# Kernel tuning notes

Measured on AMD Instinct MI355X. Metric: run time of the kernel, lower is better.

## Reference

```python
"""Two-layer hybrid decoder trunk (YOCO-style dual path).

Layer 0 (self path): block-diagonal S5 state-space mixer, Mamba-style widened with a SiLU gate.
Shared K/V: computed once from the residual stream after the last S5 layer (keys, values, forget gates).
Layer 1 (cross path): forgetting attention (FoX) whose queries come from the layer, K/V/forget gates shared.
Every sub-layer: adaLN (shift/scale/gate from conditioning c) around a pre-RMSNorm.

Inputs : x (BATCH, SEQ, D_MODEL) float32, c (BATCH, D_MODEL) float32, plus parameters.
Output : (BATCH, SEQ, D_MODEL).
"""
import math
import jax
import jax.numpy as jnp
from jax import lax

D_MODEL = 1024
BATCH = 8
SEQ = 2048
DEPTH = 2

N_A_LAYERS = DEPTH // 2
N_B_LAYERS = DEPTH - N_A_LAYERS
SSM_WIDTH = D_MODEL
GROUP = 16
N_GROUPS = SSM_WIDTH // GROUP
STATE = 64
DT_MIN = 1e-3
DT_MAX = 1e-1
N_HEADS = 16
HEAD_DIM = D_MODEL // N_HEADS
ATTN_WIDTH = N_HEADS * HEAD_DIM
Q_BLOCK = 128
EPS = 1e-6


def _rms(x, g):
    xf = x.astype(jnp.float32)
    y = xf * lax.rsqrt(jnp.mean(xf * xf, axis=-1, keepdims=True) + EPS)
    return (y * g.astype(jnp.float32)).astype(x.dtype)


def _modulation(c, w, b, n):
    m = jax.nn.silu(c) @ w + b
    return jnp.split(m[:, None, :], n, axis=-1)


def _cplx_combine(e1, e2):
    a1r, a1i, b1r, b1i = e1
    a2r, a2i, b2r, b2i = e2
    ar = a1r * a2r - a1i * a2i
    ai = a1r * a2i + a1i * a2r
    br = a2r * b1r - a2i * b1i + b2r
    bi = a2r * b1i + a2i * b1r + b2i
    return (ar, ai, br, bi)


def _s5_mixer(h, w_in, log_dt, A_re, A_im, B_re, B_im, C_re, C_im, D, w_glu, b_glu, w_out):
    bsz, L, _ = h.shape
    u, z = jnp.split(h @ w_in, 2, axis=-1)
    f32 = jnp.float32
    dt = jnp.exp(log_dt.astype(f32))[:, None]
    ar, ai = A_re.astype(f32), A_im.astype(f32)
    mag = jnp.exp(ar * dt)
    abar_r, abar_i = mag * jnp.cos(ai * dt), mag * jnp.sin(ai * dt)
    den = ar * ar + ai * ai
    nr = abar_r - 1.0
    coef_r = (nr * ar + abar_i * ai) / den
    coef_i = (abar_i * ar - nr * ai) / den
    br, bi = B_re.astype(f32), B_im.astype(f32)
    bb_r = coef_r[..., None] * br - coef_i[..., None] * bi
    bb_i = coef_r[..., None] * bi + coef_i[..., None] * br
    ug = u.astype(f32).reshape(bsz, L, N_GROUPS, GROUP)
    bu_r = jnp.einsum('blgc,gpc->blgp', ug, bb_r)
    bu_i = jnp.einsum('blgc,gpc->blgp', ug, bb_i)
    a_r = jnp.broadcast_to(abar_r[None, None], (1, L, N_GROUPS, STATE))
    a_i = jnp.broadcast_to(abar_i[None, None], (1, L, N_GROUPS, STATE))
    _, _, s_r, s_i = lax.associative_scan(_cplx_combine, (a_r, a_i, bu_r, bu_i), axis=1)
    y = (jnp.einsum('blgp,gcp->blgc', s_r, C_re.astype(f32))
         - jnp.einsum('blgp,gcp->blgc', s_i, C_im.astype(f32)))
    y = y.reshape(bsz, L, SSM_WIDTH) + D.astype(f32) * u.astype(f32)
    y = jax.nn.gelu(y)
    y = y * jax.nn.sigmoid(y @ w_glu.astype(f32) + b_glu.astype(f32))
    y = y * jax.nn.silu(z.astype(f32))
    return y.astype(h.dtype) @ w_out


def _head_rms(t, g):
    tf = t.astype(jnp.float32)
    return tf * lax.rsqrt(jnp.mean(tf * tf, axis=-1, keepdims=True) + EPS) * g.astype(jnp.float32)


def _shared_kv(x, c, g, mod_w, mod_b, kv_w, f_bias, k_norm_g):
    bsz, L, _ = x.shape
    shift, scale = _modulation(c, mod_w, mod_b, 2)
    h = _rms(x, g) * (1.0 + scale) + shift
    kvf = h @ kv_w
    k = kvf[..., :ATTN_WIDTH].reshape(bsz, L, N_HEADS, HEAD_DIM)
    v = kvf[..., ATTN_WIDTH:2 * ATTN_WIDTH].reshape(bsz, L, N_HEADS, HEAD_DIM)
    f_logit = kvf[..., 2 * ATTN_WIDTH:].astype(jnp.float32) + f_bias.astype(jnp.float32)
    k = _head_rms(k, k_norm_g)
    F = jnp.cumsum(jax.nn.log_sigmoid(f_logit), axis=1)
    return k, v, F


def _fox_mixer(h, k, v, F, w_in, q_norm_g, w_out):
    bsz, L, _ = h.shape
    nblk = L // Q_BLOCK
    q, z = jnp.split(h @ w_in, 2, axis=-1)
    q = _head_rms(q.reshape(bsz, L, N_HEADS, HEAD_DIM), q_norm_g) * (HEAD_DIM ** -0.5)
    qb = q.reshape(bsz, nblk, Q_BLOCK, N_HEADS, HEAD_DIM).transpose(1, 0, 3, 2, 4)
    fq = F.reshape(bsz, nblk, Q_BLOCK, N_HEADS).transpose(1, 0, 3, 2)
    kt = k.transpose(0, 2, 1, 3)
    vt = v.astype(jnp.float32).transpose(0, 2, 1, 3)
    fk = F.transpose(0, 2, 1)
    kpos = jnp.arange(L)

    def one_block(args):
        qi, fqi, i = args
        s = jnp.einsum('bhqd,bhkd->bhqk', qi, kt)
        s = s + fqi[..., None] - fk[:, :, None, :]
        qpos = i * Q_BLOCK + jnp.arange(Q_BLOCK)
        s = jnp.where(kpos[None, :] <= qpos[:, None], s, -jnp.inf)
        p = jax.nn.softmax(s, axis=-1)
        return jnp.einsum('bhqk,bhkd->bhqd', p, vt)

    o = lax.map(one_block, (qb, fq, jnp.arange(nblk)))
    o = o.transpose(1, 0, 3, 2, 4).reshape(bsz, L, ATTN_WIDTH)
    o = o * jax.nn.silu(z.astype(jnp.float32))
    return o.astype(h.dtype) @ w_out


def setup_inputs(seed: int = 0) -> dict:
    key = jax.random.key(seed)
    ks = iter(jax.random.split(key, 40))
    f32 = jnp.float32

    def nrm(shape, scale):
        return scale * jax.random.normal(next(ks), shape, f32)

    D, E, G, P, NA, NB = D_MODEL, SSM_WIDTH, N_GROUPS, STATE, N_A_LAYERS, N_B_LAYERS
    AW, H = ATTN_WIDTH, N_HEADS
    inp = {}
    inp['x'] = nrm((BATCH, SEQ, D), 1.0)
    inp['c'] = nrm((BATCH, D), 1.0)
    inp['a_norm_g'] = 1.0 + nrm((NA, D), 0.02)
    inp['a_mod_w'] = nrm((NA, D, 3 * D), 0.5 * D ** -0.5)
    inp['a_mod_b'] = nrm((NA, 3 * D), 0.02)
    inp['a_w_in'] = nrm((NA, D, 2 * E), D ** -0.5)
    inp['a_log_dt'] = jax.random.uniform(next(ks), (NA, G), f32, math.log(DT_MIN), math.log(DT_MAX))
    inp['a_A_re'] = -0.5 + nrm((NA, G, P), 0.01)
    inp['a_A_im'] = math.pi * jnp.broadcast_to(jnp.arange(P, dtype=f32), (NA, G, P)) + nrm((NA, G, P), 0.01)
    inp['a_B_re'] = nrm((NA, G, P, GROUP), (2 * GROUP) ** -0.5)
    inp['a_B_im'] = nrm((NA, G, P, GROUP), (2 * GROUP) ** -0.5)
    inp['a_C_re'] = nrm((NA, G, GROUP, P), 0.5)
    inp['a_C_im'] = nrm((NA, G, GROUP, P), 0.5)
    inp['a_D'] = nrm((NA, E), 1.0)
    inp['a_w_glu'] = nrm((NA, E, E), E ** -0.5)
    inp['a_b_glu'] = nrm((NA, E), 0.02)
    inp['a_w_out'] = nrm((NA, E, D), E ** -0.5)
    inp['kv_norm_g'] = 1.0 + nrm((D,), 0.02)
    inp['kv_mod_w'] = nrm((D, 2 * D), 0.5 * D ** -0.5)
    inp['kv_mod_b'] = nrm((2 * D,), 0.02)
    inp['kv_w'] = nrm((D, 2 * AW + H), D ** -0.5)
    inp['kv_f_bias'] = jax.random.uniform(next(ks), (H,), f32, 1.0, 4.0)
    inp['k_norm_g'] = 1.0 + nrm((HEAD_DIM,), 0.02)
    inp['b_norm_g'] = 1.0 + nrm((NB, D), 0.02)
    inp['b_mod_w'] = nrm((NB, D, 3 * D), 0.5 * D ** -0.5)
    inp['b_mod_b'] = nrm((NB, 3 * D), 0.02)
    inp['b_w_in'] = nrm((NB, D, 2 * AW), D ** -0.5)
    inp['q_norm_g'] = 1.0 + nrm((NB, HEAD_DIM), 0.02)
    inp['b_w_out'] = nrm((NB, AW, D), AW ** -0.5)
    return inp


def reference(x, c, a_norm_g, a_mod_w, a_mod_b, a_w_in, a_log_dt, a_A_re, a_A_im,
              a_B_re, a_B_im, a_C_re, a_C_im, a_D, a_w_glu, a_b_glu, a_w_out,
              kv_norm_g, kv_mod_w, kv_mod_b, kv_w, kv_f_bias, k_norm_g,
              b_norm_g, b_mod_w, b_mod_b, b_w_in, q_norm_g, b_w_out):
    k = v = F = None
    for layer in range(DEPTH):
        if layer < N_A_LAYERS:
            i = layer
            shift, scale, gate = _modulation(c, a_mod_w[i], a_mod_b[i], 3)
            h = _rms(x, a_norm_g[i]) * (1.0 + scale) + shift
            y = _s5_mixer(h, a_w_in[i], a_log_dt[i], a_A_re[i], a_A_im[i], a_B_re[i], a_B_im[i],
                          a_C_re[i], a_C_im[i], a_D[i], a_w_glu[i], a_b_glu[i], a_w_out[i])
            x = x + gate * y
        else:
            if layer == N_A_LAYERS:
                k, v, F = _shared_kv(x, c, kv_norm_g, kv_mod_w, kv_mod_b, kv_w, kv_f_bias, k_norm_g)
            j = layer - N_A_LAYERS
            shift, scale, gate = _modulation(c, b_mod_w[j], b_mod_b[j], 3)
            h = _rms(x, b_norm_g[j]) * (1.0 + scale) + shift
            y = _fox_mixer(h, k, v, F, b_w_in[j], q_norm_g[j], b_w_out[j])
            x = x + gate * y
    return x
```

## Files before the change

kernel.hip:

```cpp
#include <hip/hip_runtime.h>
#include <hip/hip_cooperative_groups.h>
#include <cstdio>
#include <cstdint>
namespace cg = cooperative_groups;
namespace pg8 {
#define PG8_LAS __attribute__((address_space(3)))
typedef unsigned short bf16_t;
typedef short bf16x8 __attribute__((ext_vector_type(8)));
typedef float f32x4 __attribute__((ext_vector_type(4)));
typedef unsigned u32x4 __attribute__((ext_vector_type(4)));
constexpr int BM = 256, BK = 64, HALF = 128, HTB = HALF * BK * 2  , STAGE_BYTES = 8 * HTB, NXCD = 8, WGM = 8;

__host__ __device__ __forceinline__ int lds_byte(int r, int c) { const int st = (r >> 4) * 2 + (c >> 5), rr = r & 15, cc = c & 31, ob = rr * 64 + cc * 2; return st * 1024 + (ob ^ (((ob >> 9) & 1) << 5)); }
__host__ __device__ __forceinline__ void stage_rc(int b, int& R, int& C) { const int st = b / 1024, sb = b % 1024, swz = sb ^ (((sb >> 9) & 1) << 5); R = (st >> 1) * 16 + swz / 64; C = (st & 1) * 32 + (swz % 64) / 2; }
__host__ __device__ __forceinline__ int perm32(int rho) { const int n = rho >> 4, i = rho & 15; return 8 * (i >> 2) + 4 * n + (i & 3); }

struct Unit { int pm, pn; };
struct Gemm { const bf16_t* A; const bf16_t* Bt; int M, N, K; };

struct StaticOrder {
    int nM, nN, nwg, G, c;
    __host__ __device__ void init(int M, int N, int G_, int c_) { nM = M / BM; nN = N / BM; nwg = nM * nN; G = G_; c = c_; }
    __host__ __device__ bool next(int i, Unit& u) const {
        const long L = (long)i * G + c; if (L >= nwg) return false;
// ... 466 lines not shown
  asm volatile("s_waitcnt lgkmcnt(0)\n\ts_barrier":::"memory");
  #undef DMA_K
  #undef DMA_V
  #undef CMASK
  #undef START
  #undef RESC
  #undef ROT
  #undef BIAS
}
constexpr int ATTN_LDS_BYTES=LDS_BYTES;
struct AttnTensors { const bf16* Q; const bf16* K; const bf16* V; bf16* O; const bf16* SZ; const float* LF; };
template<int THRL=8> __device__ __forceinline__ void attn_phase(char*lds,const AttnTensors&T,int vcu,int G){
  #pragma unroll 1
  for(int task=vcu;task<BATCH*NHEAD*2;task+=G){
    int tid=threadIdx.x; asm volatile("":"+v"(tid)); const int lane=tid&63,wid=tid>>6;
    const int bh=task>>1,s=task&1,b=bh/NHEAD,h=bh%NHEAD;
    { __attribute__((address_space(3))) float* Fs=(__attribute__((address_space(3))) float*)((lds_cptr)lds+LDS_FS);
      __attribute__((address_space(3))) float* WT=(__attribute__((address_space(3))) float*)((lds_cptr)lds+LDS_SCAN);
      const float* lf=T.LF+((long)b*SEQ+4*tid)*NHEAD+h;
      const float v0=lf[0],v1=lf[NHEAD],v2=lf[2*NHEAD],v3=lf[3*NHEAD];
      const float p1=v0+v1,p2=p1+v2,p3=p2+v3; float x=p3;
      #pragma unroll
      for(int off=1;off<64;off<<=1){const float y=__shfl_up(x,off); if(lane>=off)x+=y;}
      if(lane==63)WT[wid]=x;
      __syncthreads();
      float offs=0.f;
      #pragma unroll
      for(int w=0;w<NW;++w){const float tv=WT[w]; if(w<wid)offs+=tv;}
      const float ex=x-p3+offs; const float L2E=1.4426950408889634f;
      f32x4v o4; o4[0]=(ex+v0)*L2E; o4[1]=(ex+p1)*L2E; o4[2]=(ex+p2)*L2E; o4[3]=(ex+p3)*L2E;
      *(__attribute__((address_space(3))) f32x4v*)(Fs+4*tid)=o4;
      __syncthreads(); }
    #pragma unroll 1
    for(int i=0;i<4;++i){ const int qb=(i==0)?7-s:(i==1)?s:(i==2)?4+s:3-s;
      attn_unit<THRL>(b,h,qb,T.Q,T.K,T.V,T.O,T.SZ,lds); }
  }
}
#undef SBAR
#undef WAIT_BAR
}
#define GAS __attribute__((address_space(1)))
#define LAS __attribute__((address_space(3)))
typedef unsigned short bf16u;
typedef unsigned v4u __attribute__((ext_vector_type(4)));
typedef float f32x4 __attribute__((ext_vector_type(4)));
typedef float f32x16 __attribute__((ext_vector_type(16)));
typedef short bf16x8 __attribute__((ext_vector_type(8)));
#define LDS_WAIT() asm volatile("s_waitcnt lgkmcnt(0)" ::: "memory")

constexpr int NWAVES = 8;
constexpr int BATCH = 8, SEQ = 2048, D = 1024, M = BATCH * SEQ, NG = 64, NST = 64, NH = 16;
constexpr float EPS = 1e-6f;
constexpr float C2 = 0.125f * 1.4426950408889634f;

constexpr size_t MiB = 1u << 20;
constexpr size_t WS_W_IN_A = 0 * MiB, WS_W_GLU = 4 * MiB, WS_W_OUT_A = 6 * MiB, WS_W_KV = 8 * MiB, WS_W_IN_B = 12 * MiB, WS_W_OUT_B = 16 * MiB;
constexpr size_t WS_W_F = 18 * MiB;
constexpr size_t WS_MODP = 220 * MiB;
constexpr size_t WS_GATE = 21 * MiB;
constexpr size_t WS_ABAR = 21 * MiB + 128 * 1024, WS_AL = WS_ABAR + 32 * 1024, WS_BFRAG = WS_AL + 32 * 1024, WS_CFRAG = WS_BFRAG + 256 * 1024;
constexpr size_t WS_CTL = 21 * MiB + 768 * 1024, CTL_ZERO_BYTES = 16384;
constexpr size_t WS_E = 22 * MiB;
constexpr size_t WS_UZ = 24 * MiB;
constexpr size_t WS_K = 24 * MiB, WS_V = 56 * MiB;
constexpr size_t WS_R2 = 88 * MiB;
constexpr size_t WS_R3 = 120 * MiB;
constexpr size_t WS_QO = 152 * MiB, WS_SZ = 184 * MiB;
constexpr size_t WS_LF = 216 * MiB;
constexpr size_t WS_END = 224 * MiB;
constexpr int LDS_BYTES = 147456;

__device__ __forceinline__ unsigned f2bf(float f) { unsigned u = __builtin_bit_cast(unsigned, f); return (u + 0x7fffu + ((u >> 16) & 1u)) >> 16; }
__device__ __forceinline__ unsigned pk2(float lo, float hi) { return f2bf(lo) | (f2bf(hi) << 16); }
__device__ __forceinline__ float wave_sum(float v) {
#pragma unroll
    for (int o = 1; o < 64; o <<= 1) v += __shfl_xor(v, o);
    return v;
}
__host__ __device__ __forceinline__ int phys_row(int n) { const int q = n & 255; return (n - q) + 128 * ((q >> 5) & 1) + 32 * (q >> 6) + (q & 31); }

struct Args { const float* in[29]; float* out; unsigned char* ws; };

__device__ __forceinline__ void p0_transpose_item(const float* W, int ldw, int K, int N, bf16u* WT, LAS float* scr, int item, int lane) {
    const int nblk = N / 32, kb = item / nblk, nb = item % nblk, k0 = 64 * kb, n0 = 32 * nb;
#pragma unroll 8
    for (int i = 0; i < 32; ++i) { const int kk = 2 * i + (lane >> 5); scr[kk * 33 + (lane & 31)] = W[(size_t)(k0 + kk) * ldw + n0 + (lane & 31)]; }
    LDS_WAIT(); asm volatile("" ::: "memory");
    const int c = lane & 7; const int pr0 = phys_row(n0);
#pragma unroll
    for (int j = 0; j < 4; ++j) { const int n = (lane >> 3) + 8 * j; const LAS float* s = scr + (8 * c) * 33 + n;
        v4u o; o.x = pk2(s[0 * 33], s[1 * 33]); o.y = pk2(s[2 * 33], s[3 * 33]); o.z = pk2(s[4 * 33], s[5 * 33]); o.w = pk2(s[6 * 33], s[7 * 33]);
        *(v4u*)(WT + (size_t)(pr0 + n) * K + k0 + 8 * c) = o; }
    LDS_WAIT(); asm volatile("" ::: "memory");
}

__device__ __forceinline__ void sincos_d(double x, double& s, double& c) {
    const double kq = rint(x * 0.63661977236758134308), r = fma(-kq, 1.57079632679489661923, x) - kq * 6.123233995736766e-17, r2 = r * r;
    double sp = -7.6471637318198165e-13; sp = fma(sp, r2, 1.6059043836821613e-10); sp = fma(sp, r2, -2.5052108385441720e-08); sp = fma(sp, r2, 2.7557319223985893e-06);
    sp = fma(sp, r2, -1.9841269841269841e-04); sp = fma(sp, r2, 8.3333333333333332e-03); sp = fma(sp, r2, -1.6666666666666666e-01); sp = fma(sp * r2, r, r);
    double cp = 4.7794773323873853e-14; cp = fma(cp, r2, -1.1470745597729725e-11); cp = fma(cp, r2, 2.0876756987868100e-09); cp = fma(cp, r2, -2.7557319223985888e-07);
    cp = fma(cp, r2, 2.4801587301587302e-05); cp = fma(cp, r2, -1.3888888888888889e-03); cp = fma(cp, r2, 4.1666666666666664e-02); cp = fma(cp, r2, -0.5); cp = fma(cp, r2, 1.0);
    const int q = ((int)kq) & 3;
    s = (q == 0) ? sp : (q == 1) ? cp : (q == 2) ? -sp : -cp;
    c = (q == 0) ? cp : (q == 1) ? -sp : (q == 2) ? -cp : sp;
}

#define XB_TMO      128
#define XB_XCNT(j)  (256  + 64 * (j))
#define XB_XSUB(j)  (1280 + 64 * (j))
#define XB_XGEN(j)  (2304 + 64 * (j))
#define XB_TOP      3328
#define XB_TOPGEN   3392
#define XCD_BAR_WORDS 3456
#define XB_SPIN_CAP (1u << 18)

__device__ __forceinline__ unsigned xb_ld(unsigned* p)              { return __hip_atomic_load(p, __ATOMIC_RELAXED, __HIP_MEMORY_SCOPE_AGENT); }
__device__ __forceinline__ unsigned xb_add(unsigned* p, unsigned v) { return __hip_atomic_fetch_add(p, v, __ATOMIC_RELAXED, __HIP_MEMORY_SCOPE_AGENT); }
__device__ __forceinline__ unsigned xb_xcc_id() { return (unsigned)__builtin_amdgcn_s_getreg((3 << 11) | 20) & 0xFu; }
#define XB_SPIN(cond, bar) do { unsigned _sp = 0; while (cond) { __builtin_amdgcn_s_sleep(1); \
    if ((++_sp & 255u) == 0u) { if (xb_ld(&(bar)[XB_TMO])) break; if (_sp > XB_SPIN_CAP) { atomicAdd(&(bar)[XB_TMO], 1u); break; } } } } while (0)

struct XcdBarrier {
    unsigned* bar; unsigned x;
    volatile LAS unsigned* st;
};

__device__ __forceinline__ XcdBarrier xcd_barrier_post(unsigned* bar, volatile LAS unsigned* st) {
    XcdBarrier b; b.bar = bar; b.x = xb_xcc_id(); b.st = st;
    if (threadIdx.x == 0) st[2] = xb_add(&bar[XB_XCNT(b.x)], 1u);
    return b;
}
__device__ __forceinline__ void xcd_barrier_complete(unsigned* bar, unsigned x, unsigned& nloc, unsigned& nx) {
    const unsigned G = gridDim.x * gridDim.y * gridDim.z;
    unsigned sum, cnt, mine, sp = 0u;
    for (;;) {
        sum = 0u; cnt = 0u; mine = 0u;
#pragma unroll
        for (unsigned j = 0; j < 16; ++j) { const unsigned c = xb_ld(&bar[XB_XCNT(j)]); sum += c; cnt += (c > 0u) ? 1u : 0u; mine = (j == x) ? c : mine; }
        if (sum == G) break;
        __builtin_amdgcn_s_sleep(1);
        if ((++sp & 255u) == 0u) { if (xb_ld(&bar[XB_TMO])) break; if (sp > XB_SPIN_CAP) { atomicAdd(&bar[XB_TMO], 1u); break; } }
    }
    nloc = mine > 0u ? mine : 1u; nx = cnt > 0u ? cnt : 1u;
}

__device__ __forceinline__ void xcd_barrier(const XcdBarrier& b) {
    asm volatile("s_waitcnt vmcnt(0)" ::: "memory");
    __syncthreads();
    if (threadIdx.x == 0) {
        unsigned* bar = b.bar;
        __builtin_amdgcn_s_waitcnt(0);
        unsigned nloc = b.st[0], nx = b.st[1];
        if (nloc == 0u) { xcd_barrier_complete(bar, b.x, nloc, nx); b.st[0] = nloc; b.st[1] = nx; }
        const unsigned old = xb_add(&bar[XB_XSUB(b.x)], 1u);
        const unsigned gen = old / nloc;
        if (old + 1u == (gen + 1u) * nloc) {
            __builtin_amdgcn_fence(__ATOMIC_RELEASE, "agent");
            asm volatile("s_waitcnt vmcnt(0)" ::: "memory");
            const unsigned og = xb_add(&bar[XB_TOP], 1u);
            const unsigned tg = og / nx;
            if (og + 1u == (tg + 1u) * nx) xb_add(&bar[XB_TOPGEN], 1u);
            else XB_SPIN(xb_ld(&bar[XB_TOPGEN]) == tg, bar);
            __builtin_amdgcn_fence(__ATOMIC_ACQUIRE, "agent");
            xb_add(&bar[XB_XGEN(b.x)], 1u);
            asm volatile("s_waitcnt vmcnt(0)" ::: "memory");
        } else {
            XB_SPIN(xb_ld(&bar[XB_XGEN(b.x)]) == gen, bar);
            __builtin_amdgcn_fence(__ATOMIC_ACQUIRE, "agent");
            asm volatile("s_waitcnt vmcnt(0)" ::: "memory");
        }
    }
    __syncthreads();
}
#define REP_LOOP(k) REP_LOOP_(REP_P##k)
#define REP_LOOP_(n) REP_LOOP__(n)
#define REP_LOOP__(n) REP_LOOP_##n
#define REP_LOOP_1
#define REP_LOOP_2 _Pragma("unroll 1") for (int rep_ = 0; rep_ < 2; ++rep_)
#define REP_LOOP_3 _Pragma("unroll 1") for (int rep_ = 0; rep_ < 3; ++rep_)
#ifndef REP_P0
#define REP_P0 1
#endif
#ifndef REP_P1
#define REP_P1 1
#endif
#ifndef REP_P2
#define REP_P2 1
#endif
#ifndef REP_P3
#define REP_P3 1
#endif
#ifndef REP_P4
#define REP_P4 1
#endif
#ifndef REP_P5
#define REP_P5 1
#endif
#ifndef REP_P6
#define REP_P6 1
#endif
#ifndef REP_P7
#define REP_P7 1
#endif
#ifndef PH_MASK
#define PH_MASK 0x3ff
#endif
__device__ __forceinline__ float sigm_f(float x) { return __builtin_amdgcn_rcpf(1.0f + __builtin_amdgcn_exp2f(-1.4426950408889634f * x)); }
__device__ __forceinline__ float gelu_tanh(float y) { const float t = 1.5957691216057308f * (y + 0.044715f * y * y * y); return y * sigm_f(t); }
__device__ __forceinline__ int crow16(int r, int hi) { return (r & 3) + 8 * (r >> 2) + 4 * hi; }

template <int NOUT> __device__ __forceinline__ void norm_rows(const float* X, int v, int wave, int lane, const LAS float* GS0, const LAS float* SH0, bf16u* O0, const LAS float* GS1, const LAS float* SH1, bf16u* O1) {
    f32x4 gs0[4], sh0[4], gs1[4], sh1[4];
#pragma unroll
    for (int j = 0; j < 4; ++j) { gs0[j] = *(const LAS f32x4*)(GS0 + 256 * j + 4 * lane); sh0[j] = *(const LAS f32x4*)(SH0 + 256 * j + 4 * lane);
        if (NOUT == 2) { gs1[j] = *(const LAS f32x4*)(GS1 + 256 * j + 4 * lane); sh1[j] = *(const LAS f32x4*)(SH1 + 256 * j + 4 * lane); } }
#pragma unroll 2
    for (int i = 0; i < 8; ++i) { const size_t row = (size_t)(64 * v + 8 * wave + i);
        const f32x4* xr = (const f32x4*)(X + row * D) + lane;
        f32x4 x[4]; float s = 0.f;
#pragma unroll
        for (int j = 0; j < 4; ++j) { x[j] = xr[64 * j]; s += (x[j].x * x[j].x + x[j].y * x[j].y) + (x[j].z * x[j].z + x[j].w * x[j].w); }
        const float r = 1.0f / sqrtf(wave_sum(s) * (1.0f / D) + EPS);
        unsigned long long* o0 = (unsigned long long*)(O0 + row * D) + lane;
#pragma unroll
        for (int j = 0; j < 4; ++j) { const f32x4 h = x[j] * r * gs0[j] + sh0[j]; o0[64 * j] = (unsigned long long)pk2(h.x, h.y) | ((unsigned long long)pk2(h.z, h.w) << 32); }
        if (NOUT == 2) { unsigned long long* o1 = (unsigned long long*)(O1 + row * D) + lane;
#pragma unroll
            for (int j = 0; j < 4; ++j) { const f32x4 h = x[j] * r * gs1[j] + sh1[j]; o1[64 * j] = (unsigned long long)pk2(h.x, h.y) | ((unsigned long long)pk2(h.z, h.w) << 32); } }
    }
}
__device__ __forceinline__ void mod_vectors(const float* MODP, const float* bias, const float* g, int b, int cbase, LAS float* GS, LAS float* SH, int tid) {
    for (int k = tid; k < D; k += NWAVES * 64) { float sh = bias[k], sc = bias[D + k];
#pragma unroll
        for (int ks = 0; ks < 16; ++ks) { const float* p = MODP + (size_t)(ks * 8 + b) * 8192 + cbase + k; sh += p[0]; sc += p[D]; }
        GS[k] = g[k] * (1.0f + sc); SH[k] = sh; }
}

template <int PASS> __device__ __forceinline__ void s5_scan(LAS unsigned char* lds, const bf16u* UZp, bf16u* Y1, const float2* ABARp, const float2* ALp, const bf16u* BFRAGp, const bf16u* CFRAGp, const float* Dvec, int blk, int wave, int lane) {
    LAS unsigned char* Sl = lds + wave * 9728;
    LAS unsigned char* Ul = Sl + 8704;
    const int j = lane & 31, hi = lane >> 5;
    LAS f32x4* El = (LAS f32x4*)(lds + 8 * 9728);
    {
        const int seg = wave, g = blk & 63, bp = blk >> 6;
        if (PASS == 0 && seg == 7) return;
        const int seqA = (j >> 2) & 1, timeA = (j & 3) + 4 * (j >> 3);
        const bf16u* ap = UZp + ((size_t)((bp + 4 * seqA) * SEQ + seg * 256 + timeA)) * 2048 + g * 16 + 8 * hi;
        bf16x8 at[4];
#pragma unroll
        for (int q = 0; q < 4; ++q) at[q] = *(const bf16x8*)(ap + (size_t)q * 16 * 2048);
        f32x4 ev[7];
        if (PASS == 1) {
#pragma unroll
            for (int k = 0; k < 7; ++k) ev[k] = (k < seg) ? El[k * 64 + lane] : (f32x4){0.f, 0.f, 0.f, 0.f}; }
        const float2 a0 = ABARp[g * 64 + j], a1 = ABARp[g * 64 + 32 + j];
        bf16x8 bfr[4], cfr[4];
#pragma unroll
        for (int c = 0; c < 4; ++c) bfr[c] = *(const bf16x8*)(BFRAGp + ((size_t)(g * 4 + c) * 64 + lane) * 8);
        if (PASS == 1) {
#pragma unroll
            for (int c = 0; c < 4; ++c) cfr[c] = *(const bf16x8*)(CFRAGp + ((size_t)(g * 4 + c) * 64 + lane) * 8); }
        float s0r = 0.f, s0i = 0.f, s1r = 0.f, s1i = 0.f;
        if (PASS == 1) { const float2 l0 = ALp[g * 64 + j], l1 = ALp[g * 64 + 32 + j];
#pragma unroll
            for (int k = 0; k < 7; ++k) if (k < seg) { const f32x4 e = ev[k];
                const float n0r = l0.x * s0r - l0.y * s0i + e.x, n0i = l0.x * s0i + l0.y * s0r + e.y; s0r = n0r; s0i = n0i;
                const float n1r = l1.x * s1r - l1.y * s1i + e.z, n1i = l1.x * s1i + l1.y * s1r + e.w; s1r = n1r; s1i = n1i; } }
        const float dv = (PASS == 1) ? Dvec[g * 16 + (lane & 15)] : 0.f;
#pragma unroll 1
        for (int tg = 0; tg < 4; ++tg) {
#pragma unroll
            for (int tq = 0; tq < 4; ++tq) {
                const int tile = tg * 4 + tq;
                bf16x8 a = at[tq];
                asm volatile("" : "+v"(a) : "v"(s0r), "v"(s1r));
                if (tg < 3) at[tq] = *(const bf16x8*)(ap + (size_t)(tile + 4) * 16 * 2048);
                f32x16 acc[4];
#pragma unroll
                for (int c = 0; c < 4; ++c) { f32x16 z = {}; acc[c] = __builtin_amdgcn_mfma_f32_32x32x16_bf16(a, bfr[c], z, 0, 0, 0); }
                if (PASS == 1) *(LAS bf16x8*)(Ul + j * 32 + hi * 16) = a;
#pragma unroll
                for (int r = 0; r < 16; ++r) {
                    const float n0r = a0.x * s0r - a0.y * s0i + acc[0][r], n0i = a0.x * s0i + a0.y * s0r + acc[1][r]; s0r = n0r; s0i = n0i; acc[0][r] = n0r; acc[1][r] = n0i;
                    const float n1r = a1.x * s1r - a1.y * s1i + acc[2][r], n1i = a1.x * s1i + a1.y * s1r + acc[3][r]; s1r = n1r; s1i = n1i; acc[2][r] = n1r; acc[3][r] = n1i; }
                if (PASS == 1) {
#pragma unroll
                    for (int r = 0; r < 16; ++r) { const int row = crow16(r, hi);
                        *(LAS unsigned*)(Sl + row * 272 + 4 * j) = pg8::cvt_pk_bf16(acc[0][r], acc[1][r]);
                        *(LAS unsigned*)(Sl + row * 272 + 128 + 4 * j) = pg8::cvt_pk_bf16(acc[2][r], acc[3][r]); }
                    LDS_WAIT();
                    f32x4 Y[2] = {{0.f, 0.f, 0.f, 0.f}, {0.f, 0.f, 0.f, 0.f}};
#pragma unroll
                    for (int mt = 0; mt < 2; ++mt)
#pragma unroll
                        for (int ks = 0; ks < 4; ++ks) { const bf16x8 af = *(const LAS bf16x8*)(Sl + (16 * mt + (lane & 15)) * 272 + (32 * ks + 8 * (lane >> 4)) * 2);
                            Y[mt] = __builtin_amdgcn_mfma_f32_16x16x32_bf16(af, cfr[ks], Y[mt], 0, 0, 0); }
                    const int ch = lane & 15, lq = lane >> 4;
                    unsigned yoff = (unsigned)((((bp + 4 * (lq & 1)) * SEQ + seg * 256 + tile * 16 + 4 * (lq >> 1)) * D + g * 16 + ch) * 2);
                    asm volatile("" : "+v"(yoff));
                    float uv[2][4];
#pragma unroll
                    for (int mt = 0; mt < 2; ++mt)
#pragma unroll
                        for (int q = 0; q < 4; ++q) uv[mt][q] = __uint_as_float((unsigned)(*(const LAS unsigned short*)(Ul + (16 * mt + 4 * lq + q) * 32 + ch * 2)) << 16);
                    LDS_WAIT();
#pragma unroll
                    for (int mt = 0; mt < 2; ++mt)
#pragma unroll
                        for (int q = 0; q < 4; ++q) { const float y = gelu_tanh(Y[mt][q] + dv * uv[mt][q]);
                            *(bf16u*)((char*)Y1 + (yoff + (unsigned)((q + 8 * mt) * D * 2))) = (bf16u)f2bf(y); }
                }
            }
        }
        if (PASS == 0) El[seg * 64 + lane] = (f32x4){s0r, s0i, s1r, s1i};
    }
}


#define W_IN_A ((bf16u*)(GAS bf16u*)(ws + WS_W_IN_A))
#define W_GLU ((bf16u*)(GAS bf16u*)(ws + WS_W_GLU))
#define W_OUT_A ((bf16u*)(GAS bf16u*)(ws + WS_W_OUT_A))
#define W_KV ((bf16u*)(GAS bf16u*)(ws + WS_W_KV))
#define W_IN_B ((bf16u*)(GAS bf16u*)(ws + WS_W_IN_B))
#define W_OUT_B ((bf16u*)(GAS bf16u*)(ws + WS_W_OUT_B))
#define W_F ((bf16u*)(GAS bf16u*)(ws + WS_W_F))
#define MODP ((float*)(GAS float*)(ws + WS_MODP))
#define GATE ((float*)(GAS float*)(ws + WS_GATE))
#define ABAR ((float2*)(GAS float2*)(ws + WS_ABAR))
#define AL ((float2*)(GAS float2*)(ws + WS_AL))
#define BFRAG ((bf16u*)(GAS bf16u*)(ws + WS_BFRAG))
#define CFRAG ((bf16u*)(GAS bf16u*)(ws + WS_CFRAG))
#define E ((float4*)(GAS float4*)(ws + WS_E))
#define UZ ((bf16u*)(GAS bf16u*)(ws + WS_UZ))
#define KB ((bf16u*)(GAS bf16u*)(ws + WS_K))
#define VB ((bf16u*)(GAS bf16u*)(ws + WS_V))
#define R2 ((bf16u*)(GAS bf16u*)(ws + WS_R2))
#define R3 ((bf16u*)(GAS bf16u*)(ws + WS_R3))
#define QO ((bf16u*)(GAS bf16u*)(ws + WS_QO))
#define SZ ((bf16u*)(GAS bf16u*)(ws + WS_SZ))
#define LF ((float*)(GAS float*)(ws + WS_LF))
__device__ __forceinline__ const float* arg_in(const Args& a, int k) { asm volatile("" : "+s"(k)); return (const float*)(const GAS float*)a.in[k]; }
#define AIN(k) arg_in(args, (k))
#define PHASE_WS GAS unsigned char* ws = (GAS unsigned char*)args.ws; asm volatile("" : "+s"(ws))
__global__ void __launch_bounds__(NWAVES * 64, 2) fwd_mega(Args args) {
    extern __shared__ __attribute__((aligned(16))) unsigned char lds_raw[];
    cg::grid_group grid = cg::this_grid();
    LAS unsigned char* lds = (LAS unsigned char*)lds_raw;
    const int tid = threadIdx.x, lane = tid & 63, wave = __builtin_amdgcn_readfirstlane(tid >> 6);
    const int G = gridDim.x, bx = blockIdx.x;
    int vcu = (G % 8 == 0) ? (bx % 8) * (G / 8) + bx / 8 : bx;
    int gw = vcu * NWAVES + wave; const int NGW = G * NWAVES; int cid = bx;
    float* const out = args.out;
    volatile LAS unsigned* MISC = (volatile LAS unsigned*)(lds + 131072 + 320);
    if (tid < 32) MISC[tid] = 0u;
    __syncthreads();
    XcdBarrier bar = xcd_barrier_post((unsigned*)(args.ws + WS_CTL), MISC + 8);
    if (args.ws == nullptr) grid.sync();
#define GRID_BAR() xcd_barrier(bar)

#if (PH_MASK >> 0) & 1
    REP_LOOP(0) {
    PHASE_WS;
    {
        const float* cndp = AIN(1);
        LAS float* SC = (LAS float*)(lds + 73728);
        for (int idx = tid; idx < 8 * D; idx += NWAVES * 64) { const int b = idx >> 10, k = idx & 1023; const float cv = cndp[idx]; SC[k * 8 + b] = cv * sigm_f(cv); }
        __syncthreads();
        LAS float* scr = (LAS float*)(lds + wave * 8704);
        constexpr int I_2048 = (D / 64) * (2048 / 32), I_1024 = (D / 64) * (1024 / 32);
        constexpr int NT_ITEMS = 3 * I_2048 + 3 * I_1024, NITEMS = NT_ITEMS + 2048;
        for (int it = gw; it < NITEMS; it += NGW) {
            int r = it;
            if (r < NT_ITEMS) {
                if (r < I_2048) { p0_transpose_item(AIN(5), 2048, D, 2048, W_IN_A, scr, r, lane); continue; } r -= I_2048;
                if (r < I_2048) { p0_transpose_item(AIN(20), 2064, D, 2048, W_KV, scr, r, lane); continue; } r -= I_2048;
                if (r < I_2048) { p0_transpose_item(AIN(26), 2048, D, 2048, W_IN_B, scr, r, lane); continue; } r -= I_2048;
                if (r < I_1024) { p0_transpose_item(AIN(14), 1024, D, 1024, W_GLU, scr, r, lane); continue; } r -= I_1024;
                if (r < I_1024) { p0_transpose_item(AIN(16), 1024, D, 1024, W_OUT_A, scr, r, lane); continue; } r -= I_1024;
                p0_transpose_item(AIN(28), 1024, D, 1024, W_OUT_B, scr, r, lane); continue;
            }
            r -= NT_ITEMS;
            const int col = (r >> 4) * 64 + lane, ks = r & 15;
            const float* W; int ldw, cc;
            if (col < 3072) { W = AIN(3); ldw = 3072; cc = col; } else if (col < 5120) { W = AIN(18); ldw = 2048; cc = col - 3072; } else { W = AIN(24); ldw = 3072; cc = col - 5120; }
            float acc8[8] = {0.f, 0.f, 0.f, 0.f, 0.f, 0.f, 0.f, 0.f};
            const float* wp = W + (size_t)(ks * 64) * ldw + cc;
#pragma unroll 16
            for (int k = 0; k < 64; ++k) { const float w = wp[(size_t)k * ldw];
                const f32x4 s0 = *(const LAS f32x4*)(SC + (ks * 64 + k) * 8), s1 = *(const LAS f32x4*)(SC + (ks * 64 + k) * 8 + 4);
                acc8[0] += s0.x * w; acc8[1] += s0.y * w; acc8[2] += s0.z * w; acc8[3] += s0.w * w; acc8[4] += s1.x * w; acc8[5] += s1.y * w; acc8[6] += s1.z * w; acc8[7] += s1.w * w; }
#pragma unroll
            for (int b = 0; b < 8; ++b) MODP[(size_t)(ks * 8 + b) * 8192 + col] = acc8[b];
        }
        const int gtid = vcu * (NWAVES * 64) + tid, NGT = G * NWAVES * 64;
        for (int idx = gtid; idx < 16 * D; idx += NGT) { const int jf = idx >> 10, k = idx & 1023; W_F[idx] = (bf16u)f2bf(AIN(20)[(size_t)k * 2064 + 2048 + jf]); }
        for (int it = gtid; it < NG * NST * 16; it += NGT) {
            const int idx = it >> 4, ch = it & 15, g = idx >> 6, p = idx & 63;
            const double dt = exp((double)AIN(6)[g]), ar = (double)AIN(7)[idx], ai = (double)AIN(8)[idx];
            const double mag = exp(ar * dt); double sn, cs; sincos_d(ai * dt, sn, cs);
            const double abr = mag * cs, abi = mag * sn, den = ar * ar + ai * ai, nr = abr - 1.0;
            const double cr = (nr * ar + abi * ai) / den, ci = (abi * ar - nr * ai) / den;
            if (ch == 0) { ABAR[idx] = make_float2((float)abr, (float)abi);
                double pr = abr, pi = abi;
#pragma unroll
                for (int q = 0; q < 8; ++q) { const double t = pr * pr - pi * pi; pi = 2.0 * pr * pi; pr = t; }
                AL[idx] = make_float2((float)pr, (float)pi); }
            { const double br = AIN(9)[(size_t)idx * 16 + ch], bi = AIN(10)[(size_t)idx * 16 + ch]; const double bbr = cr * br - ci * bi, bbi = cr * bi + ci * br;
              const int c0 = (p >> 5) * 2, l = (ch >> 3) * 32 + (p & 31), jj = ch & 7;
              BFRAG[((size_t)(g * 4 + c0) * 64 + l) * 8 + jj] = (bf16u)f2bf((float)bbr); BFRAG[((size_t)(g * 4 + c0 + 1) * 64 + l) * 8 + jj] = (bf16u)f2bf((float)bbi); }
            { const float cre = AIN(11)[(size_t)(g * 16 + ch) * 64 + p], cim = AIN(12)[(size_t)(g * 16 + ch) * 64 + p];
#pragma unroll
              for (int ri = 0; ri < 2; ++ri) { const int kap = 2 * p + ri, ks2 = kap >> 5, l = ((kap & 31) >> 3) * 16 + ch, jj = kap & 7;
                  CFRAG[((size_t)(g * 4 + ks2) * 64 + l) * 8 + jj] = (bf16u)f2bf(ri == 0 ? cre : -cim); } }
        }
    }
#endif
    GRID_BAR();
    }
    {
        if (tid == 0) { unsigned ok = (G % 8 == 0) ? 1u : 0u;
            for (unsigned jx = 0; jx < 16; ++jx) { const unsigned c = xb_ld(&bar.bar[XB_XCNT(jx)]); ok &= (jx < 8 ? (c == (unsigned)(G / 8)) : (c == 0u)) ? 1u : 0u; }
            MISC[11] = ok; }
        __syncthreads();
        const int okm = __builtin_amdgcn_readfirstlane((int)MISC[11]), xrank = __builtin_amdgcn_readfirstlane((int)MISC[10]), xcc = (int)bar.x;
        if (okm) { cid = xrank * 8 + xcc; vcu = xcc * (G / 8) + xrank; gw = vcu * NWAVES + wave; }
    }

#if (PH_MASK >> 1) & 1
    REP_LOOP(1) {
    PHASE_WS;
    {
        if (tid < 64) { const int idx = vcu * 64 + tid; if (idx < 2 * 8 * D) { const int which = idx >> 13, b = (idx >> 10) & 7, n = idx & 1023;
                const int col = which == 0 ? 2048 + n : 5120 + 2048 + n; float s = which == 0 ? AIN(4)[2048 + n] : AIN(25)[2048 + n];
#pragma unroll
                for (int ks = 0; ks < 16; ++ks) s += MODP[(size_t)(ks * 8 + b) * 8192 + col];
                GATE[idx] = s; } }
        LAS float* GS = (LAS float*)lds; LAS float* SH = GS + D;
        for (int v = vcu; v < M / 64; v += G) {
            __syncthreads();
            mod_vectors(MODP, AIN(4), AIN(2), v >> 5, 0, GS, SH, tid);
            __syncthreads();
            norm_rows<1>(AIN(0), v, wave, lane, GS, SH, R2, GS, SH, R2);
        }
    }
#endif
    GRID_BAR();
    }

#if (PH_MASK >> 2) & 1
    REP_LOOP(2) {
    PHASE_WS;
    { pg8::Gemm g{R2, W_IN_A, M, 2048, D}; pg8::StaticOrder S; S.init(M, 2048, G, cid); pg8::EpiStore Ep{UZ, 2048};
      pg8::gemm_phase<pg8::EpiStore, pg8::StaticOrder, true, true>(lds, g, S, Ep); }
#endif
    GRID_BAR();
    }

#if (PH_MASK >> 3) & 1
    REP_LOOP(3) {
    PHASE_WS;
    for (int blk = vcu; blk < 256; blk += G) {
        __syncthreads();
        s5_scan<0>(lds, UZ, R2, ABAR, AL, BFRAG, CFRAG, AIN(13), blk, wave, lane);
        __syncthreads();
        s5_scan<1>(lds, UZ, R2, ABAR, AL, BFRAG, CFRAG, AIN(13), blk, wave, lane);
    }
#endif
    GRID_BAR();
    }

#if (PH_MASK >> 4) & 1
    REP_LOOP(4) {
    PHASE_WS;
    { pg8::Gemm g{R2, W_GLU, M, 1024, D}; pg8::StaticOrder S; S.init(M, 1024, G, cid); pg8::EpiGlu Ep{R2, UZ + 1024, AIN(15), R3};
      pg8::gemm_phase<pg8::EpiGlu, pg8::StaticOrder, true, true>(lds, g, S, Ep); }
#endif
    GRID_BAR();
    }

#if (PH_MASK >> 5) & 1
    REP_LOOP(5) {
    PHASE_WS;
    { pg8::Gemm g{R3, W_OUT_A, M, 1024, D}; pg8::StaticOrder S; S.init(M, 1024, G, cid); pg8::EpiRes Ep{AIN(0), GATE, out};
      pg8::gemm_phase<pg8::EpiRes, pg8::StaticOrder, true, true>(lds, g, S, Ep); }
#endif
    GRID_BAR();
    }

#if (PH_MASK >> 6) & 1
    REP_LOOP(6) {
    PHASE_WS;
    {
        LAS float* GS0 = (LAS float*)lds; LAS float* SH0 = GS0 + D; LAS float* GS1 = SH0 + D; LAS float* SH1 = GS1 + D;
        for (int v = vcu; v < M / 64; v += G) {
            __syncthreads();
            mod_vectors(MODP, AIN(19), AIN(17), v >> 5, 3072, GS0, SH0, tid);
            mod_vectors(MODP, AIN(25), AIN(23), v >> 5, 5120, GS1, SH1, tid);
            __syncthreads();
            norm_rows<2>(out, v, wave, lane, GS0, SH0, R2, GS1, SH1, R3);
        }
    }
#endif
    GRID_BAR();
    }

#if (PH_MASK >> 7) & 1
    REP_LOOP(7) {
    PHASE_WS;
    {
        for (int t = gw; t < M / 16; t += NGW) {
            f32x4 acc = {0.f, 0.f, 0.f, 0.f};
            const bf16u* ap = R2 + (size_t)(16 * t + (lane & 15)) * D + 8 * (lane >> 4); const bf16u* bp = W_F + (size_t)(lane & 15) * D + 8 * (lane >> 4);
#pragma unroll 8
            for (int ks = 0; ks < 32; ++ks) acc = __builtin_amdgcn_mfma_f32_16x16x32_bf16(*(const bf16x8*)(ap + ks * 32), *(const bf16x8*)(bp + ks * 32), acc, 0, 0, 0);
            const float fb = AIN(21)[lane & 15];
#pragma unroll
            for (int r = 0; r < 4; ++r) { const float xl = acc[r] + fb; const float ls = fminf(xl, 0.f) - log1pf(__expf(-fabsf(xl)));
                LF[(size_t)(16 * t + 4 * (lane >> 4) + r) * NH + (lane & 15)] = ls; }
        }
        { pg8::Gemm g{R2, W_KV, M, 2048, D}; pg8::StaticOrder S; S.init(M, 2048, G, cid); pg8::EpiHeadNorm<false> Ep{KB, VB, AIN(22), 1.0f};
          pg8::gemm_phase<pg8::EpiHeadNorm<false>, pg8::StaticOrder, true, true>(lds, g, S, Ep); }
        { pg8::Gemm g{R3, W_IN_B, M, 2048, D}; pg8::StaticOrder S; S.init(M, 2048, G, cid); pg8::EpiHeadNorm<true> Ep{QO, SZ, AIN(27), C2};
          pg8::gemm_phase<pg8::EpiHeadNorm<true>, pg8::StaticOrder, true, true>(lds, g, S, Ep); }
    }
#endif
    GRID_BAR();
    }

#if (PH_MASK >> 8) & 1
    { PHASE_WS; const attn_body::AttnTensors AT{(const attn_body::bf16*)QO, (const attn_body::bf16*)KB, (const attn_body::bf16*)VB, (attn_body::bf16*)QO, (const attn_body::bf16*)SZ, LF};
      attn_body::attn_phase<8>((char*)lds_raw, AT, vcu, G); }
#endif
    GRID_BAR();

#if (PH_MASK >> 9) & 1
    { PHASE_WS; pg8::Gemm g{QO, W_OUT_B, M, 1024, D}; pg8::StaticOrder S; S.init(M, 1024, G, cid); pg8::EpiRes Ep{out, GATE + 8 * D, out};
      pg8::gemm_phase<pg8::EpiRes, pg8::StaticOrder, true, true>(lds, g, S, Ep); }
#endif
}

extern "C" void kernel_launch(void* const* d_in, const int* in_sizes, int n_in, void* d_out, int out_size, void* d_ws, size_t ws_size, hipStream_t stream) {
    static int grid = 0;
    if (grid == 0) {
        if (n_in != 29 || out_size != M * D || ws_size < WS_END) { fprintf(stderr, "kernel_launch: unexpected problem (n_in %d out %d ws %zu)\n", n_in, out_size, ws_size); grid = -1; return; }
        int dev = 0, cus = 0, per_cu = 0;
        (void)hipGetDevice(&dev); (void)hipDeviceGetAttribute(&cus, hipDeviceAttributeMultiprocessorCount, dev);
        if (hipFuncSetAttribute((const void*)fwd_mega, hipFuncAttributeMaxDynamicSharedMemorySize, LDS_BYTES) != hipSuccess) { fprintf(stderr, "kernel_launch: hipFuncSetAttribute failed\n"); grid = -1; return; }
        if (hipOccupancyMaxActiveBlocksPerMultiprocessor(&per_cu, (const void*)fwd_mega, NWAVES * 64, LDS_BYTES) != hipSuccess || per_cu < 1) { fprintf(stderr, "kernel_launch: occupancy query says %d\n", per_cu); per_cu = 1; }
        (void)hipGetLastError();
        grid = cus > 0 ? cus : 256;
    }
    if (grid < 0) return;
    if (hipMemsetAsync((char*)d_ws + WS_CTL, 0, CTL_ZERO_BYTES, stream) != hipSuccess) { fprintf(stderr, "kernel_launch: memset failed\n"); return; }
    Args a{};
    for (int i = 0; i < 29; ++i) a.in[i] = (const float*)d_in[i];
    a.out = (float*)d_out; a.ws = (unsigned char*)d_ws;
    void* kargs[] = {&a};
    const hipError_t e = hipLaunchCooperativeKernel((const void*)fwd_mega, dim3(grid), dim3(NWAVES * 64), kargs, LDS_BYTES, stream);
    if (e != hipSuccess) fprintf(stderr, "cooperative launch failed: %s (grid %d)\n", hipGetErrorString(e), grid);
}
```

Measured before the change: 674.4 us.

## Replace grid-wide barriers with XCD-local barriers via batch-to-XCD work mapping

```diff
diff --git a/kernel.hip b/kernel.hip
--- a/kernel.hip
+++ b/kernel.hip
@@ -642,6 +642,7 @@
         __builtin_amdgcn_s_waitcnt(0);
         unsigned nloc = b.st[0], nx = b.st[1];
         if (nloc == 0u) { xcd_barrier_complete(bar, b.x, nloc, nx); b.st[0] = nloc; b.st[1] = nx; }
+        const unsigned bidx = b.st[3]; b.st[3] = bidx + 1u;
         const unsigned old = xb_add(&bar[XB_XSUB(b.x)], 1u);
         const unsigned gen = old / nloc;
         if (old + 1u == (gen + 1u) * nloc) {
@@ -652,13 +653,29 @@
             if (og + 1u == (tg + 1u) * nx) xb_add(&bar[XB_TOPGEN], 1u);
             else XB_SPIN(xb_ld(&bar[XB_TOPGEN]) == tg, bar);
             __builtin_amdgcn_fence(__ATOMIC_ACQUIRE, "agent");
-            xb_add(&bar[XB_XGEN(b.x)], 1u);
             asm volatile("s_waitcnt vmcnt(0)" ::: "memory");
         } else {
-            XB_SPIN(xb_ld(&bar[XB_XGEN(b.x)]) == gen, bar);
+            XB_SPIN(xb_ld(&bar[XB_TOPGEN]) == bidx, bar);
             __builtin_amdgcn_fence(__ATOMIC_ACQUIRE, "agent");
             asm volatile("s_waitcnt vmcnt(0)" ::: "memory");
         }
+    }
+    __syncthreads();
+}
+
+__device__ __forceinline__ void xcd_local_barrier(const XcdBarrier& b) {
+    asm volatile("s_waitcnt vmcnt(0)" ::: "memory");
+    __syncthreads();
+    if (threadIdx.x == 0) {
+        unsigned* bar = b.bar;
+        __builtin_amdgcn_s_waitcnt(0);
+        const unsigned nloc = b.st[0];
+        const unsigned lidx = b.st[5]; b.st[5] = lidx + 1u;
+        (void)xb_add(&bar[XB_XGEN(b.x)], 1u);
+        const unsigned want = (lidx + 1u) * nloc;
+        XB_SPIN(xb_ld(&bar[XB_XGEN(b.x)]) < want, bar);
+        __builtin_amdgcn_fence(__ATOMIC_ACQUIRE, "agent");
+        asm volatile("s_waitcnt vmcnt(0)" ::: "memory");
     }
     __syncthreads();
 }
@@ -704,19 +721,23 @@
 #pragma unroll
     for (int j = 0; j < 4; ++j) { gs0[j] = *(const LAS f32x4*)(GS0 + 256 * j + 4 * lane); sh0[j] = *(const LAS f32x4*)(SH0 + 256 * j + 4 * lane);
         if (NOUT == 2) { gs1[j] = *(const LAS f32x4*)(GS1 + 256 * j + 4 * lane); sh1[j] = *(const LAS f32x4*)(SH1 + 256 * j + 4 * lane); } }
-#pragma unroll 2
+    f32x4 x[8][4];
+#pragma unroll
+    for (int i = 0; i < 8; ++i) { const f32x4* xr = (const f32x4*)(X + (size_t)(64 * v + 8 * wave + i) * D) + lane;
+#pragma unroll
+        for (int j = 0; j < 4; ++j) x[i][j] = xr[64 * j]; }
+#pragma unroll
     for (int i = 0; i < 8; ++i) { const size_t row = (size_t)(64 * v + 8 * wave + i);
-        const f32x4* xr = (const f32x4*)(X + row * D) + lane;
-        f32x4 x[4]; float s = 0.f;
-#pragma unroll
-        for (int j = 0; j < 4; ++j) { x[j] = xr[64 * j]; s += (x[j].x * x[j].x + x[j].y * x[j].y) + (x[j].z * x[j].z + x[j].w * x[j].w); }
+        float s = 0.f;
+#pragma unroll
+        for (int j = 0; j < 4; ++j) s += (x[i][j].x * x[i][j].x + x[i][j].y * x[i][j].y) + (x[i][j].z * x[i][j].z + x[i][j].w * x[i][j].w);
         const float r = 1.0f / sqrtf(wave_sum(s) * (1.0f / D) + EPS);
         unsigned long long* o0 = (unsigned long long*)(O0 + row * D) + lane;
 #pragma unroll
-        for (int j = 0; j < 4; ++j) { const f32x4 h = x[j] * r * gs0[j] + sh0[j]; o0[64 * j] = (unsigned long long)pk2(h.x, h.y) | ((unsigned long long)pk2(h.z, h.w) << 32); }
+        for (int j = 0; j < 4; ++j) { const f32x4 h = x[i][j] * r * gs0[j] + sh0[j]; o0[64 * j] = (unsigned long long)pk2(h.x, h.y) | ((unsigned long long)pk2(h.z, h.w) << 32); }
         if (NOUT == 2) { unsigned long long* o1 = (unsigned long long*)(O1 + row * D) + lane;
 #pragma unroll
-            for (int j = 0; j < 4; ++j) { const f32x4 h = x[j] * r * gs1[j] + sh1[j]; o1[64 * j] = (unsigned long long)pk2(h.x, h.y) | ((unsigned long long)pk2(h.z, h.w) << 32); } }
+            for (int j = 0; j < 4; ++j) { const f32x4 h = x[i][j] * r * gs1[j] + sh1[j]; o1[64 * j] = (unsigned long long)pk2(h.x, h.y) | ((unsigned long long)pk2(h.z, h.w) << 32); } }
     }
 }
 __device__ __forceinline__ void mod_vectors(const float* MODP, const float* bias, const float* g, int b, int cbase, LAS float* GS, LAS float* SH, int tid) {
@@ -732,17 +753,13 @@
     const int j = lane & 31, hi = lane >> 5;
     LAS f32x4* El = (LAS f32x4*)(lds + 8 * 9728);
     {
-        const int seg = wave, g = blk & 63, bp = blk >> 6;
-        if (PASS == 0 && seg == 7) return;
+        const int g = blk & 63, bb_ = blk >> 6;
+        const int sgi = wave + 8 * hi;
         const int seqA = (j >> 2) & 1, timeA = (j & 3) + 4 * (j >> 3);
-        const bf16u* ap = UZp + ((size_t)((bp + 4 * seqA) * SEQ + seg * 256 + timeA)) * 2048 + g * 16 + 8 * hi;
+        const bf16u* ap = UZp + ((size_t)(bb_ * SEQ + (wave + 8 * seqA) * 128 + timeA)) * 2048 + g * 16 + 8 * hi;
         bf16x8 at[4];
 #pragma unroll
         for (int q = 0; q < 4; ++q) at[q] = *(const bf16x8*)(ap + (size_t)q * 16 * 2048);
-        f32x4 ev[7];
-        if (PASS == 1) {
-#pragma unroll
-            for (int k = 0; k < 7; ++k) ev[k] = (k < seg) ? El[k * 64 + lane] : (f32x4){0.f, 0.f, 0.f, 0.f}; }
         const float2 a0 = ABARp[g * 64 + j], a1 = ABARp[g * 64 + 32 + j];
         bf16x8 bfr[4], cfr[4];
 #pragma unroll
@@ -753,18 +770,18 @@
         float s0r = 0.f, s0i = 0.f, s1r = 0.f, s1i = 0.f;
         if (PASS == 1) { const float2 l0 = ALp[g * 64 + j], l1 = ALp[g * 64 + 32 + j];
 #pragma unroll
-            for (int k = 0; k < 7; ++k) if (k < seg) { const f32x4 e = ev[k];
-                const float n0r = l0.x * s0r - l0.y * s0i + e.x, n0i = l0.x * s0i + l0.y * s0r + e.y; s0r = n0r; s0i = n0i;
-                const float n1r = l1.x * s1r - l1.y * s1i + e.z, n1i = l1.x * s1i + l1.y * s1r + e.w; s1r = n1r; s1i = n1i; } }
+            for (int k = 0; k < 15; ++k) { const f32x4 e = El[k * 32 + j]; const bool on = k < sgi;
+                const float n0r = l0.x * s0r - l0.y * s0i + e.x, n0i = l0.x * s0i + l0.y * s0r + e.y; s0r = on ? n0r : s0r; s0i = on ? n0i : s0i;
+                const float n1r = l1.x * s1r - l1.y * s1i + e.z, n1i = l1.x * s1i + l1.y * s1r + e.w; s1r = on ? n1r : s1r; s1i = on ? n1i : s1i; } }
         const float dv = (PASS == 1) ? Dvec[g * 16 + (lane & 15)] : 0.f;
 #pragma unroll 1
-        for (int tg = 0; tg < 4; ++tg) {
+        for (int tg = 0; tg < 2; ++tg) {
 #pragma unroll
             for (int tq = 0; tq < 4; ++tq) {
                 const int tile = tg * 4 + tq;
                 bf16x8 a = at[tq];
                 asm volatile("" : "+v"(a) : "v"(s0r), "v"(s1r));
-                if (tg < 3) at[tq] = *(const bf16x8*)(ap + (size_t)(tile + 4) * 16 * 2048);
+                if (tg < 1) at[tq] = *(const bf16x8*)(ap + (size_t)(tile + 4) * 16 * 2048);
                 f32x16 acc[4];
 #pragma unroll
                 for (int c = 0; c < 4; ++c) { f32x16 z = {}; acc[c] = __builtin_amdgcn_mfma_f32_32x32x16_bf16(a, bfr[c], z, 0, 0, 0); }
@@ -786,7 +803,7 @@
                         for (int ks = 0; ks < 4; ++ks) { const bf16x8 af = *(const LAS bf16x8*)(Sl + (16 * mt + (lane & 15)) * 272 + (32 * ks + 8 * (lane >> 4)) * 2);
                             Y[mt] = __builtin_amdgcn_mfma_f32_16x16x32_bf16(af, cfr[ks], Y[mt], 0, 0, 0); }
                     const int ch = lane & 15, lq = lane >> 4;
-                    unsigned yoff = (unsigned)((((bp + 4 * (lq & 1)) * SEQ + seg * 256 + tile * 16 + 4 * (lq >> 1)) * D + g * 16 + ch) * 2);
+                    unsigned yoff = (unsigned)(((bb_ * SEQ + (wave + 8 * (lq & 1)) * 128 + tile * 16 + 4 * (lq >> 1)) * D + g * 16 + ch) * 2);
                     asm volatile("" : "+v"(yoff));
                     float uv[2][4];
 #pragma unroll
@@ -802,7 +819,7 @@
                 }
             }
         }
-        if (PASS == 0) El[seg * 64 + lane] = (f32x4){s0r, s0i, s1r, s1i};
+        if (PASS == 0) El[sgi * 32 + j] = (f32x4){s0r, s0i, s1r, s1i};
     }
 }
 
@@ -840,6 +857,7 @@
     const int G = gridDim.x, bx = blockIdx.x;
     int vcu = (G % 8 == 0) ? (bx % 8) * (G / 8) + bx / 8 : bx;
     int gw = vcu * NWAVES + wave; const int NGW = G * NWAVES; int cid = bx;
+    int xmap = 0, xrank_ = 0, xcc_ = 0;
     float* const out = args.out;
     volatile LAS unsigned* MISC = (volatile LAS unsigned*)(lds + 131072 + 320);
     if (tid < 32) MISC[tid] = 0u;
@@ -847,6 +865,7 @@
     XcdBarrier bar = xcd_barrier_post((unsigned*)(args.ws + WS_CTL), MISC + 8);
     if (args.ws == nullptr) grid.sync();
 #define GRID_BAR() xcd_barrier(bar)
+#define LOCAL_BAR() do { if (xmap) xcd_local_barrier(bar); else xcd_barrier(bar); } while (0)
 
 #if (PH_MASK >> 0) & 1
     REP_LOOP(0) {
@@ -893,7 +912,7 @@
             if (ch == 0) { ABAR[idx] = make_float2((float)abr, (float)abi);
                 double pr = abr, pi = abi;
 #pragma unroll
-                for (int q = 0; q < 8; ++q) { const double t = pr * pr - pi * pi; pi = 2.0 * pr * pi; pr = t; }
+                for (int q = 0; q < 7; ++q) { const double t = pr * pr - pi * pi; pi = 2.0 * pr * pi; pr = t; }
                 AL[idx] = make_float2((float)pr, (float)pi); }
             { const double br = AIN(9)[(size_t)idx * 16 + ch], bi = AIN(10)[(size_t)idx * 16 + ch]; const double bbr = cr * br - ci * bi, bbi = cr * bi + ci * br;
               const int c0 = (p >> 5) * 2, l = (ch >> 3) * 32 + (p & 31), jj = ch & 7;
@@ -910,17 +929,18 @@
     {
         if (tid == 0) { unsigned ok = (G % 8 == 0) ? 1u : 0u;
             for (unsigned jx = 0; jx < 16; ++jx) { const unsigned c = xb_ld(&bar.bar[XB_XCNT(jx)]); ok &= (jx < 8 ? (c == (unsigned)(G / 8)) : (c == 0u)) ? 1u : 0u; }
-            MISC[11] = ok; }
+            MISC[12] = ok; }
         __syncthreads();
-        const int okm = __builtin_amdgcn_readfirstlane((int)MISC[11]), xrank = __builtin_amdgcn_readfirstlane((int)MISC[10]), xcc = (int)bar.x;
-        if (okm) { cid = xrank * 8 + xcc; vcu = xcc * (G / 8) + xrank; gw = vcu * NWAVES + wave; }
+        const int okm = __builtin_amdgcn_readfirstlane((int)MISC[12]), xrank = __builtin_amdgcn_readfirstlane((int)MISC[10]), xcc = (int)bar.x;
+        if (okm && G == 256) { cid = xrank * 8 + xcc; vcu = xcc * (G / 8) + xrank; gw = vcu * NWAVES + wave; xmap = 1; xrank_ = xrank; xcc_ = xcc; }
     }
 
 #if (PH_MASK >> 1) & 1
     REP_LOOP(1) {
     PHASE_WS;
     {
-        if (tid < 64) { const int idx = vcu * 64 + tid; if (idx < 2 * 8 * D) { const int which = idx >> 13, b = (idx >> 10) & 7, n = idx & 1023;
+        if (tid < 64) { const int idx = xmap ? ((((xrank_ * 64 + tid) >> 10) << 13) | (xcc_ << 10) | ((xrank_ * 64 + tid) & 1023)) : vcu * 64 + tid;
+            if (idx < 2 * 8 * D) { const int which = idx >> 13, b = (idx >> 10) & 7, n = idx & 1023;
                 const int col = which == 0 ? 2048 + n : 5120 + 2048 + n; float s = which == 0 ? AIN(4)[2048 + n] : AIN(25)[2048 + n];
 #pragma unroll
                 for (int ks = 0; ks < 16; ++ks) s += MODP[(size_t)(ks * 8 + b) * 8192 + col];
@@ -934,7 +954,7 @@
         }
     }
 #endif
-    GRID_BAR();
+    LOCAL_BAR();
     }
 
 #if (PH_MASK >> 2) & 1
@@ -943,20 +963,21 @@
     { pg8::Gemm g{R2, W_IN_A, M, 2048, D}; pg8::StaticOrder S; S.init(M, 2048, G, cid); pg8::EpiStore Ep{UZ, 2048};
       pg8::gemm_phase<pg8::EpiStore, pg8::StaticOrder, true, true>(lds, g, S, Ep); }
 #endif
-    GRID_BAR();
+    LOCAL_BAR();
     }
 
 #if (PH_MASK >> 3) & 1
     REP_LOOP(3) {
     PHASE_WS;
-    for (int blk = vcu; blk < 256; blk += G) {
+    for (int it_ = 0; it_ < 2; ++it_) for (int v_ = vcu; v_ < 256; v_ += G) {
+        const int blk = (v_ >> 5) * 64 + (v_ & 31) + 32 * it_;
         __syncthreads();
         s5_scan<0>(lds, UZ, R2, ABAR, AL, BFRAG, CFRAG, AIN(13), blk, wave, lane);
         __syncthreads();
         s5_scan<1>(lds, UZ, R2, ABAR, AL, BFRAG, CFRAG, AIN(13), blk, wave, lane);
     }
 #endif
-    GRID_BAR();
+    LOCAL_BAR();
     }
 
 #if (PH_MASK >> 4) & 1
@@ -965,7 +986,7 @@
     { pg8::Gemm g{R2, W_GLU, M, 1024, D}; pg8::StaticOrder S; S.init(M, 1024, G, cid); pg8::EpiGlu Ep{R2, UZ + 1024, AIN(15), R3};
       pg8::gemm_phase<pg8::EpiGlu, pg8::StaticOrder, true, true>(lds, g, S, Ep); }
 #endif
-    GRID_BAR();
+    LOCAL_BAR();
     }
 
 #if (PH_MASK >> 5) & 1
@@ -974,7 +995,7 @@
     { pg8::Gemm g{R3, W_OUT_A, M, 1024, D}; pg8::StaticOrder S; S.init(M, 1024, G, cid); pg8::EpiRes Ep{AIN(0), GATE, out};
       pg8::gemm_phase<pg8::EpiRes, pg8::StaticOrder, true, true>(lds, g, S, Ep); }
 #endif
-    GRID_BAR();
+    LOCAL_BAR();
     }
 
 #if (PH_MASK >> 6) & 1
@@ -991,17 +1012,17 @@
         }
     }
 #endif
-    GRID_BAR();
+    LOCAL_BAR();
     }
 
 #if (PH_MASK >> 7) & 1
     REP_LOOP(7) {
     PHASE_WS;
     {
-        for (int t = gw; t < M / 16; t += NGW) {
+        for (int v_ = vcu; v_ < M / 64; v_ += G) if (wave < 4) { const int t = 4 * v_ + wave;
             f32x4 acc = {0.f, 0.f, 0.f, 0.f};
             const bf16u* ap = R2 + (size_t)(16 * t + (lane & 15)) * D + 8 * (lane >> 4); const bf16u* bp = W_F + (size_t)(lane & 15) * D + 8 * (lane >> 4);
-#pragma unroll 8
+#pragma unroll 16
             for (int ks = 0; ks < 32; ++ks) acc = __builtin_amdgcn_mfma_f32_16x16x32_bf16(*(const bf16x8*)(ap + ks * 32), *(const bf16x8*)(bp + ks * 32), acc, 0, 0, 0);
             const float fb = AIN(21)[lane & 15];
 #pragma unroll
@@ -1014,14 +1035,14 @@
           pg8::gemm_phase<pg8::EpiHeadNorm<true>, pg8::StaticOrder, true, true>(lds, g, S, Ep); }
     }
 #endif
-    GRID_BAR();
+    LOCAL_BAR();
     }
 
 #if (PH_MASK >> 8) & 1
     { PHASE_WS; const attn_body::AttnTensors AT{(const attn_body::bf16*)QO, (const attn_body::bf16*)KB, (const attn_body::bf16*)VB, (attn_body::bf16*)QO, (const attn_body::bf16*)SZ, LF};
       attn_body::attn_phase<8>((char*)lds_raw, AT, vcu, G); }
 #endif
-    GRID_BAR();
+    LOCAL_BAR();
 
 #if (PH_MASK >> 9) & 1
     { PHASE_WS; pg8::Gemm g{QO, W_OUT_B, M, 1024, D}; pg8::StaticOrder S; S.init(M, 1024, G, cid); pg8::EpiRes Ep{out, GATE + 8 * D, out};
```

Measured after the change: 660.9 us. -2.0%, faster.
